# Performance work log

Hardware: AMD Instinct MI355X
Metric: run time of the kernel (lower is better)

## Reference

```python
import jax, jax.numpy as jnp
from jax import lax

D_MODEL = 1024
BATCH = 16
SEQ = 4096
DEPTH = 4

GRID_W = 64
CTX_LEN = 256
N_MOD = 6
EPS = 1e-6
ROPE_BASE = 10000.0
QBLK = 128
NEG_INF = -1e30
A_HEADS = 12
A_NOPE = 64
A_ROPE = 32
A_QK = A_NOPE + A_ROPE
A_V = 64
A_Q_LORA = 256
A_KV_LORA = 128
A_IN = A_Q_LORA + A_KV_LORA + A_ROPE
B_GROUPS = 4
B_GDIM = 64
B_WIDTH = B_GROUPS * B_GDIM
EVEN_IN = A_IN + B_WIDTH
EVEN_MIX = A_HEADS * A_V + B_WIDTH
C_HEADS = 12
C_KV_HEADS = 4
C_GROUP = C_HEADS // C_KV_HEADS
C_HDIM = 64
C_WINDOW = 128
C_QW = C_HEADS * C_HDIM
C_KW = C_KV_HEADS * C_HDIM
D_GROUPS = 4
D_GDIM = 64
D_WIDTH = D_GROUPS * D_GDIM
D_WINDOWS = (2, 4, 8, 16)
ODD_IN = C_QW + 2 * C_KW + D_WIDTH
ODD_MIX = C_QW + D_WIDTH
D_FF = 2816
CONV_W = 3
N_EVEN = (DEPTH + 1) // 2
N_ODD = DEPTH // 2


def rmsnorm(x, g):
    xf = x.astype(jnp.float32)
    y = xf * lax.rsqrt(jnp.mean(xf * xf, axis=-1, keepdims=True) + EPS)
    return (y * g.astype(jnp.float32)).astype(x.dtype)


def modulate(u, shift, scale):
    return u * (1 + scale) + shift


def axial_rope_tables(rows, rot_dim, dtype):
    n_freq = rot_dim // 4
    inv = ROPE_BASE ** (-jnp.arange(n_freq, dtype=jnp.float32) / n_freq)
    row = jnp.broadcast_to(jnp.arange(rows, dtype=jnp.float32)[:, None], (rows, GRID_W)).reshape(-1)
    col = jnp.broadcast_to(jnp.arange(GRID_W, dtype=jnp.float32)[None, :], (rows, GRID_W)).reshape(-1)
    ang = jnp.concatenate([row[:, None] * inv, col[:, None] * inv], axis=-1)
    return jnp.cos(ang).astype(dtype), jnp.sin(ang).astype(dtype)


def apply_rope(x, cos, sin):
    h = x.shape[-1] // 2
    x1, x2 = x[..., :h], x[..., h:]
    cs, sn = cos[None, :, None, :], sin[None, :, None, :]
    return jnp.concatenate([x1 * cs - x2 * sn, x1 * sn + x2 * cs], axis=-1)


def attend_grouped(q, k, v, scale, sink=None):
    s = jnp.einsum('bqkgd,bskd->bkgqs', q, k).astype(jnp.float32) * scale
    if sink is not None:
        sk = jnp.broadcast_to(sink.astype(jnp.float32)[None, :, :, None, None], s.shape[:-1] + (1,))
        s = jnp.concatenate([s, sk], axis=-1)
    p = jax.nn.softmax(s, axis=-1)[..., :k.shape[1]].astype(v.dtype)
    return jnp.einsum('bkgqs,bskd->bqkgd', p, v)


def latent_dense_attention(q, k, v, k_ctx, v_ctx, scale):
    B, L, H, dq = q.shape
    nb = L // QBLK
    n_ctx = k_ctx.shape[1]
    qb = jnp.moveaxis(q.reshape(B, nb, QBLK, H, dq), 1, 0)

    def block(qi):
        s = jnp.concatenate([jnp.einsum('bqhd,bchd->bhqc', qi, k_ctx),
                             jnp.einsum('bqhd,bkhd->bhqk', qi, k)], axis=-1).astype(jnp.float32) * scale
        p = jax.nn.softmax(s, axis=-1).astype(v.dtype)
        return (jnp.einsum('bhqc,bchd->bqhd', p[..., :n_ctx], v_ctx)
                + jnp.einsum('bhqk,bkhd->bqhd', p[..., n_ctx:], v))

    o = lax.map(block, qb)
    return jnp.moveaxis(o, 0, 1).reshape(B, L, -1)


def window_attention(q, k, v, k_ctx, v_ctx, sink, scale):
    B, L = q.shape[:2]
    nb = L // QBLK
    n_ctx = k_ctx.shape[1]
    span = 3 * QBLK
    pad = ((0, 0), (QBLK, QBLK), (0, 0), (0, 0))
    k_pad, v_pad = jnp.pad(k, pad), jnp.pad(v, pad)
    qb = jnp.moveaxis(q.reshape((B, nb, QBLK) + q.shape[2:]), 1, 0)
    rel = jnp.arange(span)[None, :] - QBLK - jnp.arange(QBLK)[:, None]
    band = jnp.abs(rel) <= C_WINDOW
    sink_col = jnp.broadcast_to(sink.astype(jnp.float32)[None, :, :, None, None], (B, C_KV_HEADS, C_GROUP, QBLK, 1))

    def block(args):
        i, qi = args
        start = i * QBLK
        ki = lax.dynamic_slice_in_dim(k_pad, start, span, axis=1)
        vi = lax.dynamic_slice_in_dim(v_pad, start, span, axis=1)
        key_pos = start - QBLK + jnp.arange(span)
        valid = band & ((key_pos >= 0) & (key_pos < L))[None, :]
        s_ctx = jnp.einsum('bqkgd,bckd->bkgqc', qi, k_ctx).astype(jnp.float32) * scale
        s_win = jnp.einsum('bqkgd,bskd->bkgqs', qi, ki).astype(jnp.float32) * scale
        s_win = jnp.where(valid, s_win, NEG_INF)
        p = jax.nn.softmax(jnp.concatenate([s_ctx, s_win, sink_col], axis=-1), axis=-1).astype(v.dtype)
        return (jnp.einsum('bkgqc,bckd->bqkgd', p[..., :n_ctx], v_ctx)
                + jnp.einsum('bkgqs,bskd->bqkgd', p[..., n_ctx:n_ctx + span], vi))

    o = lax.map(block, (jnp.arange(nb), qb))
    return jnp.moveaxis(o, 0, 1).reshape(B, L, C_QW)


def fourier_mix(u, w_f):
    B, L, _ = u.shape
    z = u.reshape(B, L, B_GROUPS, B_GDIM).astype(jnp.float32)
    z = jnp.fft.fft2(z, axes=(1, 3), norm='ortho').real.astype(u.dtype)
    return jnp.einsum('blgc,gcd->blgd', z, w_f).reshape(B, L, B_WIDTH)


def multiscale_pool(u, w_p, p_scale):
    B, L, _ = u.shape
    z = u.reshape(B, L, D_GROUPS, D_GDIM).astype(jnp.float32)
    cs = jnp.concatenate([jnp.zeros((B, 1, D_GROUPS, D_GDIM), jnp.float32), jnp.cumsum(z, axis=1)], axis=1)
    t = jnp.arange(L)[:, None]
    half = jnp.asarray(D_WINDOWS, jnp.int32)[None, :] // 2
    lo = jnp.clip(t - half, 0, L)
    hi = jnp.clip(t + half, 0, L)
    grp = jnp.arange(D_GROUPS)[None, :]
    win_sum = cs[:, hi, grp, :] - cs[:, lo, grp, :]
    mean = win_sum / (hi - lo).astype(jnp.float32)[None, :, :, None]
    pooled = (mean - z).astype(u.dtype)
    y = jnp.einsum('blgc,gcd->blgd', pooled, w_p).reshape(B, L, D_WIDTH)
    return y * p_scale


def mla_keys_values(h, ckv_g, w_ukv, k_g):
    B, L, _ = h.shape
    ckv = h[..., A_Q_LORA:A_Q_LORA + A_KV_LORA]
    k_rope = h[..., A_Q_LORA + A_KV_LORA:A_IN]
    kv = (rmsnorm(ckv, ckv_g) @ w_ukv).reshape(B, L, A_HEADS, A_NOPE + A_V)
    k = jnp.concatenate([kv[..., :A_NOPE], jnp.broadcast_to(k_rope[:, :, None, :], (B, L, A_HEADS, A_ROPE))], axis=-1)
    return rmsnorm(k, k_g), kv[..., A_NOPE:]


def mla_queries(h, cq_g, w_uq, q_g):
    B, L, _ = h.shape
    q = (rmsnorm(h[..., :A_Q_LORA], cq_g) @ w_uq).reshape(B, L, A_HEADS, A_QK)
    return rmsnorm(q, q_g)


def rope_tail(x, cos, sin):
    return jnp.concatenate([x[..., :A_NOPE], apply_rope(x[..., A_NOPE:], cos, sin)], axis=-1)


def even_mixer(u_ctx, u_lat, w_in, cq_g, ckv_g, w_uq, w_ukv, q_g, k_g, w_f, w_out, cos, sin, ctx_out):
    scale = A_QK ** -0.5
    B, L, _ = u_lat.shape
    h_ctx = u_ctx @ w_in
    h_lat = u_lat @ w_in
    k_ctx, v_ctx = mla_keys_values(h_ctx, ckv_g, w_ukv, k_g)
    k_lat, v_lat = mla_keys_values(h_lat, ckv_g, w_ukv, k_g)
    q_lat = rope_tail(mla_queries(h_lat, cq_g, w_uq, q_g), cos, sin)
    k_lat = rope_tail(k_lat, cos, sin)
    o_lat = latent_dense_attention(q_lat, k_lat, v_lat, k_ctx, v_ctx, scale)
    y_lat = jnp.concatenate([o_lat, fourier_mix(h_lat[..., A_IN:], w_f)], axis=-1) @ w_out
    y_ctx = None
    if ctx_out:
        Bc, C, _ = u_ctx.shape
        q_ctx = mla_queries(h_ctx, cq_g, w_uq, q_g)[:, :, :, None, :]
        o_ctx = attend_grouped(q_ctx, k_ctx, v_ctx, scale).reshape(Bc, C, -1)
        y_ctx = jnp.concatenate([o_ctx, fourier_mix(h_ctx[..., A_IN:], w_f)], axis=-1) @ w_out
    return y_ctx, y_lat


def gqa_keys_values(h, k_g):
    B, L, _ = h.shape
    k = rmsnorm(h[..., C_QW:C_QW + C_KW].reshape(B, L, C_KV_HEADS, C_HDIM), k_g)
    v = h[..., C_QW + C_KW:C_QW + 2 * C_KW].reshape(B, L, C_KV_HEADS, C_HDIM)
    return k, v


def gqa_queries(h, q_g):
    B, L, _ = h.shape
    return rmsnorm(h[..., :C_QW].reshape(B, L, C_HEADS, C_HDIM), q_g)


def odd_mixer(u_ctx, u_lat, w_in, q_g, k_g, sink, w_p, p_scale, w_out, cos, sin, ctx_out):
    scale = C_HDIM ** -0.5
    B, L, _ = u_lat.shape
    h_ctx = u_ctx @ w_in
    h_lat = u_lat @ w_in
    k_ctx, v_ctx = gqa_keys_values(h_ctx, k_g)
    k_lat, v_lat = gqa_keys_values(h_lat, k_g)
    q_lat = apply_rope(gqa_queries(h_lat, q_g), cos, sin).reshape(B, L, C_KV_HEADS, C_GROUP, C_HDIM)
    k_lat = apply_rope(k_lat, cos, sin)
    o_lat = window_attention(q_lat, k_lat, v_lat, k_ctx, v_ctx, sink, scale)
    y_lat = jnp.concatenate([o_lat, multiscale_pool(h_lat[..., C_QW + 2 * C_KW:], w_p, p_scale)], axis=-1) @ w_out
    y_ctx = None
    if ctx_out:
        Bc, C, _ = u_ctx.shape
        q_ctx = gqa_queries(h_ctx, q_g).reshape(Bc, C, C_KV_HEADS, C_GROUP, C_HDIM)
        o_ctx = attend_grouped(q_ctx, k_ctx, v_ctx, scale, sink).reshape(Bc, C, C_QW)
        y_ctx = jnp.concatenate([o_ctx, multiscale_pool(h_ctx[..., C_QW + 2 * C_KW:], w_p, p_scale)], axis=-1) @ w_out
    return y_ctx, y_lat


def conv_ffn(u, w_up, conv_w, conv_b, w_down):
    h = u @ w_up
    hp = jnp.pad(h, ((0, 0), (1, 1), (0, 0)))
    h = hp[:, :-2] * conv_w[0] + hp[:, 1:-1] * conv_w[1] + hp[:, 2:] * conv_w[2] + conv_b
    return (jax.nn.silu(h[..., :D_FF]) * h[..., D_FF:]) @ w_down


def setup_inputs(seed: int = 0) -> dict:
    key = jax.random.key(seed)
    ks = iter(jax.random.split(key, 32))
    D = D_MODEL

    def nrm(shape, scale):
        return jax.random.normal(next(ks), shape, jnp.float32) * scale

    def gain(shape):
        return 1.0 + nrm(shape, 0.02)

    return {
        'x': nrm((BATCH, SEQ, D), 1.0),
        'c': nrm((BATCH, D), 1.0),
        'ctx': nrm((BATCH, CTX_LEN, D), 1.0),
        'c_ctx': nrm((D,), 1.0),
        'mod_w': nrm((DEPTH, D, N_MOD * D), 0.5 * D ** -0.5),
        'mod_b': nrm((DEPTH, N_MOD * D), 0.01),
        'norm1_g': gain((DEPTH, D)),
        'norm2_g': gain((DEPTH, D)),
        'mla_w_in': nrm((N_EVEN, D, EVEN_IN), D ** -0.5),
        'mla_cq_g': gain((N_EVEN, A_Q_LORA)),
        'mla_ckv_g': gain((N_EVEN, A_KV_LORA)),
        'mla_w_uq': nrm((N_EVEN, A_Q_LORA, A_HEADS * A_QK), A_Q_LORA ** -0.5),
        'mla_w_ukv': nrm((N_EVEN, A_KV_LORA, A_HEADS * (A_NOPE + A_V)), A_KV_LORA ** -0.5),
        'mla_q_g': gain((N_EVEN, A_QK)),
        'mla_k_g': gain((N_EVEN, A_QK)),
        'fnet_w': nrm((N_EVEN, B_GROUPS, B_GDIM, B_GDIM), B_GDIM ** -0.5),
# ... rest of the reference not shown
```

## Files before the change

### kernel.hip

```cpp
#include <hip/hip_runtime.h>
#include <hip/hip_cooperative_groups.h>
#include <cstdio>
#include <cstdint>
namespace cg = cooperative_groups;

#define REP_NORM 1
#define REP_GIN 1
#define REP_G3 1
#define REP_ATTE 1
#define REP_FNET 1
#define REP_ATTO 1
#define REP_WOUT 1
#define REP_UP 1
#define REP_DN 1
#define REP_P0 1
#define REP_EW 1
#define REP_SYNC 1
#define PROBE_MODE 0
#define REPLOOP(N) int nrep_ = (N); asm volatile("" : "+s"(nrep_)); for (int rep_ = 0; rep_ < nrep_; ++rep_)

constexpr int NB = 16, SEQ = 4096, NCTX = 256, DM = 1024, TB = SEQ + NCTX, T = NB * TB;
constexpr int DFF = 2816, U2B = 4608;
constexpr float EPS = 1e-6f;
constexpr float LOG2E = 1.4426950408889634f;
// ... 48 lines not shown
    for (int o = 1; o < 64; o <<= 1) v += __shfl_xor(v, o);
    return v;
}
__device__ __forceinline__ float half_sum(float v) {
#pragma unroll
    for (int o = 1; o < 32; o <<= 1) v += __shfl_xor(v, o);
    return v;
}

namespace pg8 {
constexpr int BM = 256, BK = 64, HALF = 128, HTB = HALF * BK * 2, STAGE_BYTES = 8 * HTB, NXCD = 8, WGM = 8;
__device__ __forceinline__ int lds_byte(int r, int c) { const int st = (r >> 4) * 2 + (c >> 5), rr = r & 15, cc = c & 31, ob = rr * 64 + cc * 2; return st * 1024 + (ob ^ (((ob >> 9) & 1) << 5)); }
__device__ __forceinline__ void stage_rc(int b, int& R, int& C) { const int st = b / 1024, sb = b % 1024, swz = sb ^ (((sb >> 9) & 1) << 5); R = (st >> 1) * 16 + swz / 64; C = (st & 1) * 32 + (swz % 64) / 2; }
__device__ __forceinline__ int perm32(int rho) { const int n = rho >> 4, i = rho & 15; return 8 * (i >> 2) + 4 * n + (i & 3); }

struct Unit { int pm, pn, arow, brow, orow, ocol, aux, bt; };
struct Gemm { const bf16_t* A; const bf16_t* Bt; int lda, ldb, K; };

template <class Map> struct Order {
    int nM, nN, nwg, G, c; Map map;
    __device__ __forceinline__ void init(int nM_, int nN_, int G_, int c_, const Map& m) { nM = nM_; nN = nN_; nwg = nM * nN; G = G_; c = c_; map = m; }
    __device__ __forceinline__ bool next(int i, Unit& u) const {
        const long L = (long)i * G + c; if (L >= nwg) return false;
        int wgid = (int)L; { const int q = nwg / NXCD, r = nwg % NXCD, xcd = wgid % NXCD, off = wgid / NXCD; wgid = (xcd < r ? xcd * (q + 1) : r * (q + 1) + (xcd - r) * q) + off; }
        const int nig = WGM * nN, gid = wgid / nig, fm = gid * WGM, gsz = (nM - fm) < WGM ? (nM - fm) : WGM;
        u.pm = fm + ((wgid % nig) % gsz); u.pn = (wgid % nig) / gsz; map(u); return true;
    }
};

struct EpiBf16 {
    static constexpr bool PERM = true;
    bf16_t* O0; int ld0; bf16_t* O1; int ld1;
    __device__ __forceinline__ void operator()(const f32x4 (&acc)[2][2][4][2], const Unit& u, int wr, int wc, int fr, int fq, LAS unsigned char*) const {
        bf16_t* base = u.aux ? O1 : O0; const int ldc = u.aux ? ld1 : ld0;
        const int row0 = u.orow + wr * 64 + fr, col0 = u.ocol + wc * 32 + 8 * fq;
#pragma unroll
        for (int ai = 0; ai < 2; ++ai)
#pragma unroll
            for (int m = 0; m < 4; ++m) { bf16_t* rowp = base + (size_t)(row0 + ai * HALF + m * 16) * ldc + col0;
#pragma unroll
                for (int bj = 0; bj < 2; ++bj) { const f32x4 v0 = acc[ai][bj][m][0], v1 = acc[ai][bj][m][1];
                    u32x4 w; w.x = cvt_pk_bf16(v0[0], v0[1]); w.y = cvt_pk_bf16(v0[2], v0[3]); w.z = cvt_pk_bf16(v1[0], v1[1]); w.w = cvt_pk_bf16(v1[2], v1[3]);
                    *(u32x4*)(rowp + bj * HALF) = w; } }
    }
};

struct EpiRes {
    static constexpr bool PERM = false;
    const float* xin; float* xout; const float* cin; float* cout; const float* mods_l; int gidx; float gs;
    __device__ __forceinline__ void operator()(const f32x4 (&acc)[2][2][4][2], const Unit& u, int wr, int wc, int fr, int fq, LAS unsigned char*) const {
        const float* src = u.aux ? cin : xin; float* dst = u.aux ? cout : xout;
        const float* gate = mods_l + (size_t)(u.aux ? 16 : u.bt) * 6144 + gidx * 1024;
        const int row0 = u.orow + wr * 64 + fr, col0 = u.ocol + wc * 32 + 4 * fq;
#pragma unroll
        for (int bj = 0; bj < 2; ++bj)
#pragma unroll
            for (int n = 0; n < 2; ++n) { const int col = col0 + bj * HALF + n * 16; const f32x4 g4 = *(const f32x4*)(gate + col) * gs;
#pragma unroll
                for (int ai = 0; ai < 2; ++ai)
#pragma unroll
                    for (int m = 0; m < 4; ++m) { const size_t off = (size_t)(row0 + ai * HALF + m * 16) * DM + col;
                        const f32x4 x4 = *(const f32x4*)(src + off); *(f32x4*)(dst + off) = x4 + g4 * acc[ai][bj][m][n]; } }
    }
};

__device__ __forceinline__ float dpp_ror1(float v) { return __int_as_float(__builtin_amdgcn_update_dpp(__float_as_int(v), __float_as_int(v), 0x121, 0xf, 0xf, false)); }
__device__ __forceinline__ float dpp_ror15(float v) { return __int_as_float(__builtin_amdgcn_update_dpp(__float_as_int(v), __float_as_int(v), 0x12F, 0xf, 0xf, false)); }
__device__ __forceinline__ float silu_f(float x) { return x * __builtin_amdgcn_rcpf(1.0f + __expf(-x)); }

struct EpiUp {
    static constexpr bool PERM = false;
    bf16_t* Hd; const float* cw; const float* cb;
    __device__ __forceinline__ void operator()(const f32x4 (&acc)[2][2][4][2], const Unit& u, int wr, int wc, int fr, int fq, LAS unsigned char* lds) const {
        LAS float* hal = (LAS float*)(lds + STAGE_BYTES);
        if (fr == 0) {
#pragma unroll
            for (int ai = 0; ai < 2; ++ai)
#pragma unroll
                for (int bj = 0; bj < 2; ++bj)
#pragma unroll
                    for (int n = 0; n < 2; ++n) *(LAS f32x4*)(hal + ((2 * ai + wr) * 2 + 0) * 256 + bj * 128 + wc * 32 + n * 16 + 4 * fq) = acc[ai][bj][0][n];
        }
        if (fr == 15) {
#pragma unroll
            for (int ai = 0; ai < 2; ++ai)
#pragma unroll
                for (int bj = 0; bj < 2; ++bj)
#pragma unroll
                    for (int n = 0; n < 2; ++n) *(LAS f32x4*)(hal + ((2 * ai + wr) * 2 + 1) * 256 + bj * 128 + wc * 32 + n * 16 + 4 * fq) = acc[ai][bj][3][n];
        }
        asm volatile("s_waitcnt lgkmcnt(0)" ::: "memory"); __builtin_amdgcn_s_barrier(); asm volatile("" ::: "memory");
        const int rmin = u.aux ? 0 : 1, rmax = u.bt;
        const f32x4 zero4 = {0.f, 0.f, 0.f, 0.f};
#pragma unroll
        for (int ai = 0; ai < 2; ++ai) {
            const int g = 2 * ai + wr;
#pragma unroll
            for (int n = 0; n < 2; ++n) {
                const int chb = u.ocol + wc * 32 + n * 16 + 4 * fq;
                const int colh = wc * 32 + n * 16 + 4 * fq;
                f32x4 w0[2], w1[2], w2[2], bb[2], uh[2], dh[2];
#pragma unroll
                for (int bj = 0; bj < 2; ++bj) { const int ch = bj * DFF + chb;
                    w0[bj] = *(const f32x4*)(cw + ch); w1[bj] = *(const f32x4*)(cw + 2 * DFF + ch); w2[bj] = *(const f32x4*)(cw + 4 * DFF + ch); bb[bj] = *(const f32x4*)(cb + ch);
                    uh[bj] = zero4; dh[bj] = zero4;
                    if (g > 0) uh[bj] = *(LAS f32x4*)(hal + ((g - 1) * 2 + 1) * 256 + bj * 128 + colh);
                    if (g < 3) dh[bj] = *(LAS f32x4*)(hal + ((g + 1) * 2 + 0) * 256 + bj * 128 + colh); }
#pragma unroll
                for (int m = 0; m < 4; ++m) {
                    f32x4 res[2];
#pragma unroll
                    for (int bj = 0; bj < 2; ++bj) {
                        const f32x4 cur = acc[ai][bj][m][n];
                        const f32x4 prv = m > 0 ? acc[ai][bj][m > 0 ? m - 1 : 0][n] : uh[bj];
                        const f32x4 nxt = m < 3 ? acc[ai][bj][m < 3 ? m + 1 : 3][n] : dh[bj];
                        f32x4 up, dn;
#pragma unroll
                        for (int j = 0; j < 4; ++j) { up[j] = dpp_ror1(fr == 15 ? prv[j] : cur[j]); dn[j] = dpp_ror15(fr == 0 ? nxt[j] : cur[j]); }
                        if (m == 0) { if (fr == 0) up = uh[bj]; }
                        if (m == 3) { if (fr == 15) dn = dh[bj]; }
                        res[bj] = w0[bj] * up + w1[bj] * cur + w2[bj] * dn + bb[bj];
                    }
                    const int r = ai * HALF + wr * 64 + m * 16 + fr;
                    if (r >= rmin && r <= rmax) {
                        const f32x4 gq = res[0], vq = res[1];
                        u32x2 w; w.x = cvt_pk_bf16(silu_f(gq[0]) * vq[0], silu_f(gq[1]) * vq[1]); w.y = cvt_pk_bf16(silu_f(gq[2]) * vq[2], silu_f(gq[3]) * vq[3]);
                        *(u32x2*)(Hd + (size_t)(u.orow + r) * DFF + chb) = w;
                    }
                }
            }
        }
    }
};

template <class Epi, class Sched>
__device__ __forceinline__ void gemm_phase(LAS unsigned char* lds, const Gemm g, const Sched& S, const Epi& E) {
    int tid = threadIdx.x; asm volatile("" : "+v"(tid));
    const int wid = __builtin_amdgcn_readfirstlane(tid >> 6), lane = tid & 63, wr = wid >> 2, wc = wid & 3, fr = lane & 15, fq = lane >> 4;
    int K = g.K, lda_ = g.lda, ldb_ = g.ldb; asm volatile("" : "+s"(K), "+s"(lda_), "+s"(ldb_));
    const int nt = K / BK;
    unsigned voffA[2], voffB[2];
#pragma unroll
    for (int i = 0; i < 2; ++i) { int R, C; stage_rc(tid * 16 + i * 8192, R, C); const int Rb = Epi::PERM ? ((R & ~31) + perm32(R & 31)) : R;
        voffA[i] = (unsigned)(R * lda_ + C) * 2u; voffB[i] = (unsigned)(Rb * ldb_ + C) * 2u; }
    const size_t kstep = (size_t)(BK * 2);
    const size_t hstepA = (size_t)HALF * lda_ * 2, hstepB = (size_t)HALF * ldb_ * 2;
    const unsigned ldsw = (unsigned)wid * 1024u;
    const int aoff = lds_byte(wr * 64 + fr, fq * 8), boff = lds_byte(wc * 32 + fr, fq * 8);
#define PG8_SA(b, h) (((b) * 2 + (h)) * HTB)
#define PG8_SB(b, h) ((4 + (b) * 2 + (h)) * HTB)
#define PG8_STAGE(bufoff, gbase, voff) do { _Pragma("unroll") for (int _i = 0; _i < 2; ++_i) \
        __builtin_amdgcn_global_load_lds((const unsigned*)((const char*)(gbase) + (voff)[_i]), (LAS unsigned*)(lds + (bufoff) + ldsw + _i * 8192), 16, 0, 0); } while (0)
#define PG8_LDA(dst, b, h) do { _Pragma("unroll") for (int m = 0; m < 4; ++m) _Pragma("unroll") for (int k = 0; k < 2; ++k) dst[m][k] = *(const LAS bf16x8*)(lds + PG8_SA(b, h) + aoff + m * 2048 + k * 1024); } while (0)
#define PG8_LDB(dst, b, h) do { _Pragma("unroll") for (int n = 0; n < 2; ++n) _Pragma("unroll") for (int k = 0; k < 2; ++k) dst[n][k] = *(const LAS bf16x8*)(lds + PG8_SB(b, h) + boff + n * 2048 + k * 1024); } while (0)
#define PG8_MMA(ai, bj, At, Bt) do { __builtin_amdgcn_s_setprio(1); _Pragma("unroll") for (int m = 0; m < 4; ++m) _Pragma("unroll") for (int n = 0; n < 2; ++n) _Pragma("unroll") for (int k = 0; k < 2; ++k) \
        acc[ai][bj][m][n] = __builtin_amdgcn_mfma_f32_16x16x32_bf16(Bt[n][k], At[m][k], acc[ai][bj][m][n], 0, 0, 0); __builtin_amdgcn_s_setprio(0); } while (0)
#define PG8_WAIT_V(n) asm volatile("s_waitcnt vmcnt(" #n ")" ::: "memory")
#define PG8_WAIT_L(n) asm volatile("s_waitcnt lgkmcnt(" #n ")" ::: "memory")
#define PG8_BAR __builtin_amdgcn_s_barrier()
#define PG8_SCHED __builtin_amdgcn_sched_barrier(0)
    Unit cur, nxt; int ui = 0;
    if (!S.next(0, cur)) return;
    f32x4 acc[2][2][4][2];
#pragma unroll
    for (int a = 0; a < 2; ++a)
#pragma unroll
        for (int b = 0; b < 2; ++b)
#pragma unroll
            for (int m = 0; m < 4; ++m)
#pragma unroll
                for (int n = 0; n < 2; ++n) acc[a][b][m][n] = (f32x4){0.f, 0.f, 0.f, 0.f};
    bf16x8 At[4][2], B0[2][2], B1[2][2];
    const char* cA = (const char*)g.A + (size_t)cur.arow * lda_ * 2; const char* cB = (const char*)g.Bt + (size_t)cur.brow * ldb_ * 2;
    PG8_STAGE(PG8_SB(0, 0), cB, voffB); PG8_STAGE(PG8_SB(0, 1), cB + hstepB, voffB); PG8_STAGE(PG8_SA(0, 0), cA, voffA); PG8_STAGE(PG8_SA(0, 1), cA + hstepA, voffA);
    if (wr == 1) PG8_BAR;
    PG8_WAIT_V(2); PG8_BAR;
// ... 128 lines not shown
    { auto rr = __builtin_amdgcn_permlane32_swap(__float_as_uint(mx), __float_as_uint(mx), false, false); mx = __builtin_fmaxf(__uint_as_float(rr[0]), __uint_as_float(rr[1])); }
    if (__builtin_expect(__any(mx > 8.0f), 0)) {
        const float dl = mx > 8.0f ? mx : 0.f; mrun += dl;
        const float alpha = __builtin_amdgcn_exp2f(-dl); lsum *= alpha;
#pragma unroll
        for (int r = 0; r < 16; ++r) { sa0[r] -= dl; sa1[r] -= dl; sb0[r] -= dl; sb1[r] -= dl; o0[r] *= alpha; o1[r] *= alpha; }
    }
}
#define VLOAD(dst, j) do { dst[0] = vtr(vb + (j) * 1024); dst[1] = vtr(vb + (j) * 1024 + 512); dst[2] = vtr(vb + 8192 + (j) * 1024); dst[3] = vtr(vb + 8192 + (j) * 1024 + 512); } while (0)
#define PVMMA(src, P_) do { const bf16x8 v0_ = {src[0][0], src[0][1], src[0][2], src[0][3], src[1][0], src[1][1], src[1][2], src[1][3]}, v1_ = {src[2][0], src[2][1], src[2][2], src[2][3], src[3][0], src[3][1], src[3][2], src[3][3]}; \
        const bf16x8 p_ = (P_); o0 = __builtin_amdgcn_mfma_f32_32x32x16_bf16(v0_, p_, o0, 0, 0, 0); o1 = __builtin_amdgcn_mfma_f32_32x32x16_bf16(v1_, p_, o1, 0, 0, 0); } while (0)
__device__ __forceinline__ void attn_softmax_pv(const LAS unsigned char* vb, f32x16& sa0, f32x16& sa1, f32x16& sb0, f32x16& sb1, f32x16& o0, f32x16& o1, float& lsum) {
    v4i16_t vf[2][4];
    VLOAD(vf[0], 0);
    float p0 = 0.f, p1 = 0.f, p2 = 0.f, p3 = 0.f;
    exp4(sa0, 0, p0, p1); exp4(sa0, 4, p2, p3); exp4(sa0, 8, p0, p1); exp4(sa0, 12, p2, p3);
    exp4(sa1, 0, p0, p1); exp4(sa1, 4, p2, p3); exp4(sa1, 8, p0, p1); exp4(sa1, 12, p2, p3);
    VLOAD(vf[1], 1); ATT_SCHED(); PVMMA(vf[0], pack8(sa0, 0)); exp4(sb0, 0, p0, p1); exp4(sb0, 4, p2, p3); ATT_SCHED();
    VLOAD(vf[0], 2); ATT_SCHED(); PVMMA(vf[1], pack8(sa0, 8)); exp4(sb0, 8, p0, p1); exp4(sb0, 12, p2, p3); ATT_SCHED();
    VLOAD(vf[1], 3); ATT_SCHED(); PVMMA(vf[0], pack8(sa1, 0)); exp4(sb1, 0, p0, p1); exp4(sb1, 4, p2, p3); ATT_SCHED();
    VLOAD(vf[0], 4); ATT_SCHED(); PVMMA(vf[1], pack8(sa1, 8)); exp4(sb1, 8, p0, p1); exp4(sb1, 12, p2, p3); ATT_SCHED();
    lsum += (p0 + p1) + (p2 + p3);
    VLOAD(vf[1], 5); ATT_SCHED(); PVMMA(vf[0], pack8(sb0, 0)); ATT_SCHED();
    VLOAD(vf[0], 6); ATT_SCHED(); PVMMA(vf[1], pack8(sb0, 8)); ATT_SCHED();
    VLOAD(vf[1], 7); ATT_SCHED(); PVMMA(vf[0], pack8(sb1, 0)); ATT_SCHED();
    PVMMA(vf[1], pack8(sb1, 8));
}
__device__ __forceinline__ void attn_softmax_keep(f32x16& sa0, f32x16& sa1, f32x16& sb0, f32x16& sb1, bf16x8 (&pw)[8], float& lsum) {
    float p0 = 0.f, p1 = 0.f, p2 = 0.f, p3 = 0.f;
    exp4(sa0, 0, p0, p1); exp4(sa0, 4, p2, p3); exp4(sa0, 8, p0, p1); exp4(sa0, 12, p2, p3); pw[0] = pack8(sa0, 0); pw[1] = pack8(sa0, 8);
    exp4(sa1, 0, p0, p1); exp4(sa1, 4, p2, p3); exp4(sa1, 8, p0, p1); exp4(sa1, 12, p2, p3); pw[2] = pack8(sa1, 0); pw[3] = pack8(sa1, 8);
    exp4(sb0, 0, p0, p1); exp4(sb0, 4, p2, p3); exp4(sb0, 8, p0, p1); exp4(sb0, 12, p2, p3); pw[4] = pack8(sb0, 0); pw[5] = pack8(sb0, 8);
    exp4(sb1, 0, p0, p1); exp4(sb1, 4, p2, p3); exp4(sb1, 8, p0, p1); exp4(sb1, 12, p2, p3); pw[6] = pack8(sb1, 0); pw[7] = pack8(sb1, 8);
    lsum += (p0 + p1) + (p2 + p3);
}
__device__ __forceinline__ void attn_pv_all(const LAS unsigned char* vb, const bf16x8 (&pw)[8], f32x16& o0, f32x16& o1) {
    v4i16_t vf[2][4];
    VLOAD(vf[0], 0);
    VLOAD(vf[1], 1); ATT_SCHED(); PVMMA(vf[0], pw[0]); ATT_SCHED();
    VLOAD(vf[0], 2); ATT_SCHED(); PVMMA(vf[1], pw[1]); ATT_SCHED();
    VLOAD(vf[1], 3); ATT_SCHED(); PVMMA(vf[0], pw[2]); ATT_SCHED();
    VLOAD(vf[0], 4); ATT_SCHED(); PVMMA(vf[1], pw[3]); ATT_SCHED();
    VLOAD(vf[1], 5); ATT_SCHED(); PVMMA(vf[0], pw[4]); ATT_SCHED();
    VLOAD(vf[0], 6); ATT_SCHED(); PVMMA(vf[1], pw[5]); ATT_SCHED();
    VLOAD(vf[1], 7); ATT_SCHED(); PVMMA(vf[0], pw[6]); ATT_SCHED();
    PVMMA(vf[1], pw[7]);
}
#undef VLOAD
#undef PVMMA
#undef ATT_SCHED

template <int DQ, bool WIN, int MODE = 0>
__device__ __forceinline__ void attn_unit(LAS unsigned char* lds, const bf16_t* Qp, int ldq, const bf16_t* Kp, int ldk, const bf16_t* Vp, int ldv, bf16_t* Op,
                                          int n1, int s2, int e2, int q0pos, float m_init, bool has_sink) {
    constexpr int NDK = DQ / 16, CH = DQ / 8, NKC = DQ / 32, KST = DQ * 2 + 16, KBUF = 128 * KST, VBUF = 16384, VOFF = 2 * KBUF;
    int tid = threadIdx.x; asm volatile("" : "+v"(tid));
    const int lane = tid & 63, wid = __builtin_amdgcn_readfirstlane(tid >> 6), l31 = lane & 31, hi = lane >> 5;
    const bool late = wid >= 4;
    bf16x8 qf[NDK];
    { const bf16_t* qrow = Qp + (size_t)(32 * wid + l31) * ldq + 8 * hi;
#pragma unroll
      for (int dk = 0; dk < NDK; ++dk) qf[dk] = *(const bf16x8*)(qrow + 16 * dk); }
    f32x16 o0, o1;
#pragma unroll
    for (int r = 0; r < 16; ++r) { o0[r] = 0.f; o1[r] = 0.f; }
    float mrun = 0.f, lsum = (has_sink && hi == 0) ? __builtin_amdgcn_exp2f(m_init) : 0.f;
    const int qw = q0pos + 32 * wid;
    const int vlane = (4 * hi + ((lane & 15) >> 2)) * 64 + ((lane >> 4) & 1) * 32 + (lane & 3) * 8;
    u32x4 kr[NKC], vr[2];
#define ATT_TILE(i_) ((i_) < n1 ? (i_) : s2 + ((i_) - n1))
#define ATT_LOAD(t) do { const bf16_t* kp_ = Kp + (size_t)(t) * 64 * ldk; const bf16_t* vp_ = Vp + (size_t)(t) * 64 * ldv; \
        _Pragma("unroll") for (int m_ = 0; m_ < NKC; ++m_) { const int c_ = tid + 512 * m_; kr[m_] = *(const GAS u32x4*)(kp_ + (size_t)(c_ / CH) * ldk + (c_ % CH) * 8); } \
        _Pragma("unroll") for (int m_ = 0; m_ < 2; ++m_) { const int c_ = tid + 512 * m_; vr[m_] = *(const GAS u32x4*)(vp_ + (size_t)(c_ >> 3) * ldv + (c_ & 7) * 8); } } while (0)
#define ATT_STORE(kb_, vb_) do { \
        _Pragma("unroll") for (int m_ = 0; m_ < NKC; ++m_) { const int c_ = tid + 512 * m_; *(LAS u32x4*)(lds + (kb_) * KBUF + (c_ / CH) * KST + (c_ % CH) * 16) = kr[m_]; } \
        _Pragma("unroll") for (int m_ = 0; m_ < 2; ++m_) { const int c_ = tid + 512 * m_; *(LAS u32x4*)(lds + VOFF + (vb_) * VBUF + ((c_ & 7) >> 2) * 8192 + (c_ >> 3) * 64 + (c_ & 3) * 16) = vr[m_]; } } while (0)
#define ATT_BAR() asm volatile("s_waitcnt lgkmcnt(0)\n\ts_barrier" ::: "memory")
    const int nst = (n1 + (e2 - s2)) >> 1;
    ATT_LOAD(0); ATT_STORE(0, 0);
    ATT_BAR();
    if (!late) {
        int vcur = 0;
        for (int I = 0; I < nst; ++I) {
            const int t = ATT_TILE(2 * I);
            if (I + 1 < nst) { const int tn = ATT_TILE(2 * I + 2); ATT_LOAD(tn); }
            bool active = true; if (WIN && t >= 4) { const int k0 = (t - 4) * 64; active = (k0 + 127 >= qw - 128) && (k0 <= qw + 31 + 128); }
            const int vnext = vcur == 2 ? 0 : vcur + 1;
            if (active) { f32x16 sa0, sa1, sb0, sb1;
                attn_qk<DQ, WIN>(lds, (I & 1) * KBUF, t, qf, o0, o1, mrun, lsum, sa0, sa1, sb0, sb1, l31, hi, qw);
                attn_softmax_pv(lds + VOFF + vcur * VBUF + vlane, sa0, sa1, sb0, sb1, o0, o1, lsum); }
            if (I + 1 < nst) ATT_STORE((I + 1) & 1, vnext);
            vcur = vnext;
            ATT_BAR();
        }
    } else {
        bf16x8 pw[8]; bool havep = false; int pvoff = 0;
        int vcur = 0;
        for (int I = 0; I < nst; ++I) {
            const int t = ATT_TILE(2 * I);
            if (I + 1 < nst) { const int tn = ATT_TILE(2 * I + 2); ATT_LOAD(tn); }
            bool active = true; if (WIN && t >= 4) { const int k0 = (t - 4) * 64; active = (k0 + 127 >= qw - 128) && (k0 <= qw + 31 + 128); }
            const int vnext = vcur == 2 ? 0 : vcur + 1;
            if (havep) attn_pv_all(lds + VOFF + pvoff + vlane, pw, o0, o1);
            havep = false;
            if (active) { f32x16 sa0, sa1, sb0, sb1;
                attn_qk<DQ, WIN>(lds, (I & 1) * KBUF, t, qf, o0, o1, mrun, lsum, sa0, sa1, sb0, sb1, l31, hi, qw);
                attn_softmax_keep(sa0, sa1, sb0, sb1, pw, lsum); havep = true; pvoff = vcur * VBUF; }
            if (I + 1 < nst) ATT_STORE((I + 1) & 1, vnext);
            vcur = vnext;
            ATT_BAR();
        }
        if (havep) attn_pv_all(lds + VOFF + pvoff + vlane, pw, o0, o1);
    }
    ATT_BAR();
#undef ATT_TILE
// ... 149 lines not shown
        for (int e = 0; e < 8; ++e) ss += x[e] * x[e];
        ss = half_sum(ss);
        const float r_q = rsqrtf(__shfl(ss, 0) * (1.0f / 256.0f) + EPS), r_kv = rsqrtf(__shfl(ss, 32) * (1.0f / 128.0f) + EPS);
#pragma unroll
        for (int rd = 0; rd < 3; ++rd) {
            const int hd = 4 * rd + g16;
            { float y[8], o[8]; unpack8(qv[rd], y); float s2 = 0.f;
#pragma unroll
              for (int e = 0; e < 8; ++e) { y[e] *= r_q; s2 += y[e] * y[e]; }
              s2 += __shfl_xor(s2, 8); s2 += __shfl_xor(s2, 4); s2 += __shfl_xor(s2, 2); s2 += __shfl_xor(s2, 1);
              const float sc = rsqrtf(s2 * (1.0f / 96.0f) + EPS);
#pragma unroll
              for (int e = 0; e < 8; ++e) { y[e] *= sc * qg[e]; o[e] = __shfl_xor(y[e], 2); }
              if (c16 >= 8) {
#pragma unroll
                  for (int e = 0; e < 8; ++e) y[e] = c16 < 10 ? y[e] * cs[e] - o[e] * sn[e] : o[e] * sn[e] + y[e] * cs[e]; }
#pragma unroll
              for (int e = 0; e < 8; ++e) y[e] *= QS;
              if (act) *(u32x4*)(qrow + hd * 128 + 8 * c16) = pack8f(y); }
            { float y[8], o[8]; unpack8(kv[rd], y); float s2 = 0.f; const float pre = c16 < 8 ? r_kv : 1.0f;
#pragma unroll
              for (int e = 0; e < 8; ++e) { y[e] *= pre; s2 += y[e] * y[e]; }
              s2 += __shfl_xor(s2, 8); s2 += __shfl_xor(s2, 4); s2 += __shfl_xor(s2, 2); s2 += __shfl_xor(s2, 1);
              const float sc = rsqrtf(s2 * (1.0f / 96.0f) + EPS);
#pragma unroll
              for (int e = 0; e < 8; ++e) { y[e] *= sc * kg[e]; o[e] = __shfl_xor(y[e], 2); }
              if (c16 >= 8) {
#pragma unroll
                  for (int e = 0; e < 8; ++e) y[e] = c16 < 10 ? y[e] * cs[e] - o[e] * sn[e] : o[e] * sn[e] + y[e] * cs[e]; }
              if (act) *(u32x4*)(Kout + (size_t)R * 1152 + hd * 96 + 8 * c16) = pack8f(y); }
        }
        { float y[8]; unpack8(vv[0], y);
#pragma unroll
          for (int e = 0; e < 8; ++e) y[e] *= r_kv;
          *(u32x4*)(kvrow + (lane >> 3) * 128 + 64 + 8 * (lane & 7)) = pack8f(y);
          if (lane < 32) { unpack8(vv[1], y);
#pragma unroll
              for (int e = 0; e < 8; ++e) y[e] *= r_kv;
              *(u32x4*)(kvrow + ((lane + 64) >> 3) * 128 + 64 + 8 * (lane & 7)) = pack8f(y); } }
    }
}

__device__ __forceinline__ void ew_odd(const Ctx& a, int j, int gw, int ngw, int lane) {
    bf16_t* H = (bf16_t*)(a.ws + WS_H); bf16_t* PO = (bf16_t*)(a.ws + WS_POOL);
    const float QS = 0.125f * LOG2E;
    const f32x2v* ropeT = (const f32x2v*)(a.ws + WS_ROPE_O);
    const int c8 = lane & 7, hl = lane >> 3;
    float qg[8], kg[8];
#pragma unroll
    for (int e = 0; e < 8; ++e) { qg[e] = a.inp(I_WQG)[j * 64 + 8 * c8 + e]; kg[e] = a.inp(I_WKG)[j * 64 + 8 * c8 + e]; }
    for (int R = gw; R < T; R += ngw) {
        const int p = R % TB; const int pos = p - NCTX; const bool lat = pos >= 0;
        bf16_t* hrow = H + (size_t)R * 1536;
        u32x4 qk[2]; qk[0] = *(const u32x4*)(hrow + 8 * lane); qk[1] = *(const u32x4*)(hrow + 512 + 8 * lane);
        float cs[8], sn[8];
#pragma unroll
        for (int e = 0; e < 8; ++e) { cs[e] = 1.f; sn[e] = 0.f; }
        if (lat) {
#pragma unroll
            for (int e = 0; e < 8; ++e) { const f32x2v t = ropeT[pos * 32 + 8 * (c8 & 3) + e]; cs[e] = t.x; sn[e] = t.y; } }
        const int tpos = lat ? pos : p, Ls = lat ? SEQ : NCTX;
        { const int pc = lane & 31, g = pc >> 3, half = 1 << g;
          const int lo = tpos - half < 0 ? 0 : tpos - half, hi = tpos + half > Ls ? Ls : tpos + half;
          float sum[8];
#pragma unroll
          for (int e = 0; e < 8; ++e) sum[e] = 0.f;
          if (lane < 32) {
              for (int tt = lo; tt < hi; ++tt) { float z[8]; unpack8(*(const u32x4*)(hrow + (ptrdiff_t)(tt - tpos) * 1536 + 1280 + 8 * pc), z);
#pragma unroll
                  for (int e = 0; e < 8; ++e) sum[e] += z[e]; }
              const float rc = 1.0f / (float)(hi - lo); float z[8]; unpack8(*(const u32x4*)(hrow + 1280 + 8 * pc), z);
#pragma unroll
              for (int e = 0; e < 8; ++e) sum[e] = sum[e] * rc - z[e];
              *(u32x4*)(PO + (size_t)R * 256 + 8 * pc) = pack8f(sum); } }
#pragma unroll
        for (int rd = 0; rd < 2; ++rd) {
            const int hd = 8 * rd + hl; const bool isq = hd < 12;
            float y[8], o[8]; unpack8(qk[rd], y); float s2 = 0.f;
#pragma unroll
            for (int e = 0; e < 8; ++e) s2 += y[e] * y[e];
            s2 += __shfl_xor(s2, 4); s2 += __shfl_xor(s2, 2); s2 += __shfl_xor(s2, 1);
            const float sc = rsqrtf(s2 * (1.0f / 64.0f) + EPS);
#pragma unroll
            for (int e = 0; e < 8; ++e) { y[e] *= sc * (isq ? qg[e] : kg[e]); o[e] = __shfl_xor(y[e], 4); }
#pragma unroll
            for (int e = 0; e < 8; ++e) y[e] = c8 < 4 ? y[e] * cs[e] - o[e] * sn[e] : o[e] * sn[e] + y[e] * cs[e];
            const float osc = isq ? QS : 1.0f;
#pragma unroll
            for (int e = 0; e < 8; ++e) y[e] *= osc;
            *(u32x4*)(hrow + 512 * rd + 8 * lane) = pack8f(y);
        }
    }
}

#define XB_TMO      128
#define XB_XCNT(j)  (256  + 64 * (j))
#define XB_XSUB(j)  (1280 + 64 * (j))
#define XB_XGEN(j)  (2304 + 64 * (j))
#define XB_TOP      3328
#define XB_TOPGEN   3392
#define XCD_BAR_WORDS 3456
#define XB_SPIN_CAP (1u << 18)
__device__ __forceinline__ unsigned xb_ld(unsigned* p)              { return __hip_atomic_load(p, __ATOMIC_RELAXED, __HIP_MEMORY_SCOPE_AGENT); }
__device__ __forceinline__ unsigned xb_add(unsigned* p, unsigned v) { return __hip_atomic_fetch_add(p, v, __ATOMIC_RELAXED, __HIP_MEMORY_SCOPE_AGENT); }
__device__ __forceinline__ unsigned xb_xcc_id() { return (unsigned)__builtin_amdgcn_s_getreg((3 << 11) | 20) & 0xFu; }
#define XB_SPIN(cond, bar) do { unsigned _sp = 0; while (cond) { __builtin_amdgcn_s_sleep(1); \
    if ((++_sp & 255u) == 0u) { if (xb_ld(&(bar)[XB_TMO])) break; if (_sp > XB_SPIN_CAP) { atomicAdd(&(bar)[XB_TMO], 1u); break; } } } } while (0)
struct XcdBarrier { unsigned* bar; unsigned x; volatile LAS unsigned* st; };
__device__ __forceinline__ XcdBarrier xcd_barrier_post(unsigned* bar, volatile LAS unsigned* st) {
    XcdBarrier b; b.bar = bar; b.x = xb_xcc_id(); b.st = st;
    int tid_ = threadIdx.x; asm volatile("" : "+v"(tid_));
    if (tid_ == 0) (void)xb_add(&bar[XB_XCNT(b.x)], 1u);
    return b;
}
__device__ __forceinline__ void xcd_barrier_complete(unsigned* bar, unsigned x, unsigned& nloc, unsigned& nx) {
    const unsigned G = gridDim.x * gridDim.y * gridDim.z;
    unsigned sum, cnt, mine, sp = 0u;
    for (;;) {
        sum = 0u; cnt = 0u; mine = 0u;
#pragma unroll
        for (unsigned j = 0; j < 16; ++j) { const unsigned c = xb_ld(&bar[XB_XCNT(j)]); sum += c; cnt += (c > 0u) ? 1u : 0u; mine = (j == x) ? c : mine; }
        if (sum == G) break;
        __builtin_amdgcn_s_sleep(1);
        if ((++sp & 255u) == 0u) { if (xb_ld(&bar[XB_TMO])) break; if (sp > XB_SPIN_CAP) { atomicAdd(&bar[XB_TMO], 1u); break; } }
    }
    nloc = mine > 0u ? mine : 1u; nx = cnt > 0u ? cnt : 1u;
}
__device__ __forceinline__ void xcd_barrier(const XcdBarrier& b) {
    asm volatile("s_waitcnt vmcnt(0)" ::: "memory");
    __syncthreads();
    int tid_ = threadIdx.x; asm volatile("" : "+v"(tid_));
    if (tid_ == 0) {
        unsigned* bar = b.bar;
        __builtin_amdgcn_s_waitcnt(0);
        unsigned nloc = b.st[0], nx = b.st[1];
        if (nloc == 0u) { xcd_barrier_complete(bar, b.x, nloc, nx); b.st[0] = nloc; b.st[1] = nx; }
        const unsigned old = xb_add(&bar[XB_XSUB(b.x)], 1u);
        const unsigned gen = old / nloc;
        if (old + 1u == (gen + 1u) * nloc) {
            __builtin_amdgcn_fence(__ATOMIC_RELEASE, "agent");
            asm volatile("s_waitcnt vmcnt(0)" ::: "memory");
            const unsigned og = xb_add(&bar[XB_TOP], 1u);
            const unsigned tg = og / nx;
// ... 113 lines not shown
            PHASE_BEGIN
#ifndef SKIP_G3
                { REPLOOP(REP_G3) {
                { pg8::Gemm g{Hb, (const bf16_t*)(wsl + WS_WUQ) + (size_t)j * 1536 * 256, 768, 256, 256};
                  pg8::Order<pg8::MapStd> S; S.init(T / 256, 6, G, bx, pg8::MapStd{0}); pg8::EpiBf16 E{Qb, 1536, Qb, 1536}; pg8::gemm_phase(lds, g, S, E); }
                { pg8::Gemm g{Hb + 256, (const bf16_t*)(wsl + WS_WUKV) + (size_t)j * 1536 * 128, 768, 128, 128};
                  pg8::Order<pg8::MapStd> S; S.init(T / 256, 6, G, bx, pg8::MapStd{0}); pg8::EpiBf16 E{KVb, 1536, KVb, 1536}; pg8::gemm_phase(lds, g, S, E); }
                { pg8::Gemm g{(const bf16_t*)(wsl + WS_WF) + (size_t)j * 512 * 256, Hb + 416, 256, 768, 256};
                  pg8::Order<pg8::MapZ> S; S.init(2, T / 256, G, bx, pg8::MapZ{}); pg8::EpiBf16 E{ZL, 8192, ZC, 512}; pg8::gemm_phase(lds, g, S, E); }
                } }
#endif
            PHASE_END
            PHASE_BEGIN
#ifndef SKIP_EWE
                ew_even(a, j, gw, ngw, lane);
#endif
            PHASE_END
            PHASE_BEGIN
#ifndef SKIP_ATTE
                const bf16_t* Kb = (const bf16_t*)(wsl + WS_U);
                const int nu = 3072 + (ctx_out ? 192 : 0);
                { REPLOOP(REP_ATTE)
                for (int uid = vcu; uid < nu; uid += G) {
                    if (uid < 3072) { const int bh = uid >> 4, qb = uid & 15, b = bh / 12, h = bh % 12; const size_t base = (size_t)b * TB, qrow = base + NCTX + qb * 256;
                        attn_unit<96, false>(lds, Qb + qrow * 1536 + h * 128, 1536, Kb + base * 1152 + h * 96, 1152, KVb + base * 1536 + h * 128 + 64, 1536, MIX + qrow * DM + h * 64, 68, 0, 0, 0, -1e30f, false); }
                    else { const int bh = uid - 3072, b = bh / 12, h = bh % 12; const size_t base = (size_t)b * TB;
                        attn_unit<96, false>(lds, Qb + base * 1536 + h * 128, 1536, Kb + base * 1152 + h * 96, 1152, KVb + base * 1536 + h * 128 + 64, 1536, MIX + base * DM + h * 64, 4, 0, 0, 0, -1e30f, false); }
                } }
#ifndef SKIP_ATTE_G
                { REPLOOP(REP_FNET) {
                { pg8::Gemm g{DFTL, ZL, 8192, 8192, 8192};
                  pg8::Order<pg8::MapFnetL> S; S.init(256, 1, G, bx, pg8::MapFnetL{}); pg8::EpiBf16 E{MIX, DM, MIX, DM}; pg8::gemm_phase(lds, g, S, E); }
                if (ctx_out) { pg8::Gemm g{DFTC, ZC, 512, 512, 512};
                  pg8::Order<pg8::MapFnetC> S; S.init(16, 1, G, bx, pg8::MapFnetC{}); pg8::EpiBf16 E{MIX, DM, MIX, DM}; pg8::gemm_phase(lds, g, S, E); }
                } }
#endif
#endif
            PHASE_END
        } else {
            PHASE_BEGIN
#ifndef SKIP_EWO
                ew_odd(a, j, gw, ngw, lane);
#endif
            PHASE_END
            PHASE_BEGIN
#ifndef SKIP_ATTO
                const float* sink = a.inp(I_SINK) + j * 12;
                const int nu = 3072 + (ctx_out ? 192 : 0);
                { REPLOOP(REP_ATTO)
                for (int uid = vcu; uid < nu; uid += G) {
                    if (uid < 3072) { const int bh = uid >> 4, qb = uid & 15, b = bh / 12, h = bh % 12, kvh = h / 3; const size_t base = (size_t)b * TB, qrow = base + NCTX + qb * 256;
                        int lt0 = qb * 4 - 2, lt1 = qb * 4 + 6; if (lt0 < 0) lt0 = 0; if (lt1 > 64) lt1 = 64;
                        attn_unit<64, true>(lds, Hb + qrow * 1536 + h * 64, 1536, Hb + base * 1536 + 768 + kvh * 64, 1536, Hb + base * 1536 + 1024 + kvh * 64, 1536, MIX + qrow * DM + h * 64,
                                            4, 4 + lt0, 4 + lt1, qb * 256, sink[h] * LOG2E, true); }
                    else { const int bh = uid - 3072, b = bh / 12, h = bh % 12, kvh = h / 3; const size_t base = (size_t)b * TB;
                        attn_unit<64, true>(lds, Hb + base * 1536 + h * 64, 1536, Hb + base * 1536 + 768 + kvh * 64, 1536, Hb + base * 1536 + 1024 + kvh * 64, 1536, MIX + base * DM + h * 64,
                                            4, 0, 0, 0, sink[h] * LOG2E, true); }
                } }
                { pg8::Gemm g{POOL, (const bf16_t*)(wsl + WS_WP) + (size_t)j * 256 * 256, 256, 256, 256};
                  pg8::Order<pg8::MapStd> S; S.init(T / 256, 1, G, bx, pg8::MapStd{768}); pg8::EpiBf16 E{MIX, DM, MIX, DM}; pg8::gemm_phase(lds, g, S, E); }
#endif
            PHASE_END
        }

        PHASE_BEGIN
#ifndef SKIP_WOUT
            pg8::Gemm g{MIX, (const bf16_t*)(wsl + (even ? WS_WOUTE : WS_WOUTO)) + (size_t)j * DM * DM, DM, DM, DM};
            pg8::Order<pg8::MapRes> S; S.init(ctx_out ? 272 : 256, 4, G, bx, pg8::MapRes{ctx_out ? 1 : 0});
            { REPLOOP(REP_WOUT) { pg8::EpiRes E{rep_ ? (const float*)a.out : xin, a.out, rep_ ? (const float*)hctx : cin, hctx, mods_l, 2, rep_ ? 0.f : 1.f}; pg8::gemm_phase(lds, g, S, E); } }
#endif
        PHASE_END

        PHASE_BEGIN
#ifndef SKIP_NORM2
            { REPLOOP(REP_NORM)
            norm_pass(a.out, hctx, a.inp(I_N2G) + layer * DM, mods_l, 3, 4, U, true, !ctx_out, gw, ngw, lane); }
#endif
        PHASE_END

        PHASE_BEGIN
#ifndef SKIP_UP
            pg8::Gemm g{U, (const bf16_t*)(wsl + WS_WUP), DM, DM, DM};
            pg8::Order<pg8::MapUp> S; S.init(ctx_out ? 288 : 272, 22, G, bx, pg8::MapUp{ctx_out ? 1 : 0});
            pg8::EpiUp E{HID, a.inp(I_CONVW) + (size_t)layer * 3 * 2 * DFF, a.inp(I_CONVB) + (size_t)layer * 2 * DFF}; { REPLOOP(REP_UP) pg8::gemm_phase(lds, g, S, E); }
#endif
        PHASE_END

        PHASE_BEGIN
#ifndef SKIP_DN
            pg8::Gemm g{HID, (const bf16_t*)(wsl + ((layer & 1) ? WS_WDN2 : WS_WDN)), DFF, DFF, DFF};
            pg8::Order<pg8::MapRes> S; S.init(ctx_out ? 272 : 256, 4, G, bx, pg8::MapRes{ctx_out ? 1 : 0});
            { REPLOOP(REP_DN) { pg8::EpiRes E{a.out, a.out, hctx, hctx, mods_l, 5, rep_ ? 0.f : 1.f}; pg8::gemm_phase(lds, g, S, E); } }
            if (layer < 3) {
                const int nfree = (ctx_out && G == 256) ? 192 : G, first = (ctx_out && G == 256) ? 64 : 0;
                if (bx >= first) ffn_weights(a, layer + 1, scr, (bx - first) * 8 + wave, nfree * 8, lane);
            }
#endif
        PHASE_END
    }
#undef PHASE_BEGIN
#undef PHASE_END
#undef U
#undef MIX
#undef Hb
#undef Qb
#undef KVb
#undef ZL
#undef ZC
#undef HID
#undef POOL
// ... 30 lines not shown
```

Baseline: 12.95 ms.

## Fuse Q RMSNorm and RoPE into windowed attention; stage conv weights in LDS

The odd-layer elementwise pass no longer normalises and rotates the Q heads. That work now happens inside the windowed attention unit on the Q fragment after loading, using a precomputed RoPE table. This removes a read-modify-write of the Q region of H, but every query tile does extra normalisation, table lookups and conversion. Separately, the ConvFFN up-projection epilogue stages its conv weights and bias in LDS once per tile, and the residual epilogue writes through buffer stores.

```diff
diff --git a/kernel.hip b/kernel.hip
--- a/kernel.hip
+++ b/kernel.hip
@@ -124,6 +124,7 @@
         const float* src = u.aux ? cin : xin; float* dst = u.aux ? cout : xout;
         const float* gate = mods_l + (size_t)(u.aux ? 16 : u.bt) * 6144 + gidx * 1024;
         const int row0 = u.orow + wr * 64 + fr, col0 = u.ocol + wc * 32 + 4 * fq;
+        const __amdgpu_buffer_rsrc_t rs = __builtin_amdgcn_make_buffer_rsrc((void*)dst, 0, 0x40000000, 0x00020000);
 #pragma unroll
         for (int bj = 0; bj < 2; ++bj)
 #pragma unroll
@@ -132,7 +133,7 @@
                 for (int ai = 0; ai < 2; ++ai)
 #pragma unroll
                     for (int m = 0; m < 4; ++m) { const size_t off = (size_t)(row0 + ai * HALF + m * 16) * DM + col;
-                        const f32x4 x4 = *(const f32x4*)(src + off); *(f32x4*)(dst + off) = x4 + g4 * acc[ai][bj][m][n]; } }
+                        const f32x4 x4 = *(const f32x4*)(src + off); __builtin_amdgcn_raw_buffer_store_b128(__builtin_bit_cast(u32x4, x4 + g4 * acc[ai][bj][m][n]), rs, (unsigned)(off * 4), 0, 16); } }
     }
 };
 
@@ -145,6 +146,11 @@
     bf16_t* Hd; const float* cw; const float* cb;
     __device__ __forceinline__ void operator()(const f32x4 (&acc)[2][2][4][2], const Unit& u, int wr, int wc, int fr, int fq, LAS unsigned char* lds) const {
         LAS float* hal = (LAS float*)(lds + STAGE_BYTES);
+        LAS float* cwl = (LAS float*)(lds + 140288);
+        const int tid_ = (wr * 4 + wc) * 64 + fq * 16 + fr;
+        float cwv[2];
+#pragma unroll
+        for (int q = 0; q < 2; ++q) { const int e = tid_ + 512 * q, t = e >> 8, bj = (e >> 7) & 1, c = e & 127; cwv[q] = t < 3 ? cw[t * (2 * DFF) + bj * DFF + u.ocol + c] : cb[bj * DFF + u.ocol + c]; }
         if (fr == 0) {
 #pragma unroll
             for (int ai = 0; ai < 2; ++ai)
@@ -161,7 +167,9 @@
 #pragma unroll
                     for (int n = 0; n < 2; ++n) *(LAS f32x4*)(hal + ((2 * ai + wr) * 2 + 1) * 256 + bj * 128 + wc * 32 + n * 16 + 4 * fq) = acc[ai][bj][3][n];
         }
+        cwl[tid_] = cwv[0]; cwl[tid_ + 512] = cwv[1];
         asm volatile("s_waitcnt lgkmcnt(0)" ::: "memory"); __builtin_amdgcn_s_barrier(); asm volatile("" ::: "memory");
+        int fr_ = fr, fq_ = fq; asm volatile("" : "+v"(fr_), "+v"(fq_));
         const int rmin = u.aux ? 0 : 1, rmax = u.bt;
         const f32x4 zero4 = {0.f, 0.f, 0.f, 0.f};
 #pragma unroll
@@ -169,12 +177,12 @@
             const int g = 2 * ai + wr;
 #pragma unroll
             for (int n = 0; n < 2; ++n) {
-                const int chb = u.ocol + wc * 32 + n * 16 + 4 * fq;
-                const int colh = wc * 32 + n * 16 + 4 * fq;
+                const int chb = u.ocol + wc * 32 + n * 16 + 4 * fq_;
+                const int colh = wc * 32 + n * 16 + 4 * fq_;
                 f32x4 w0[2], w1[2], w2[2], bb[2], uh[2], dh[2];
 #pragma unroll
-                for (int bj = 0; bj < 2; ++bj) { const int ch = bj * DFF + chb;
-                    w0[bj] = *(const f32x4*)(cw + ch); w1[bj] = *(const f32x4*)(cw + 2 * DFF + ch); w2[bj] = *(const f32x4*)(cw + 4 * DFF + ch); bb[bj] = *(const f32x4*)(cb + ch);
+                for (int bj = 0; bj < 2; ++bj) { const int cl = bj * 128 + colh;
+                    w0[bj] = *(const LAS f32x4*)(cwl + 0 * 256 + cl); w1[bj] = *(const LAS f32x4*)(cwl + 1 * 256 + cl); w2[bj] = *(const LAS f32x4*)(cwl + 2 * 256 + cl); bb[bj] = *(const LAS f32x4*)(cwl + 3 * 256 + cl);
                     uh[bj] = zero4; dh[bj] = zero4;
                     if (g > 0) uh[bj] = *(LAS f32x4*)(hal + ((g - 1) * 2 + 1) * 256 + bj * 128 + colh);
                     if (g < 3) dh[bj] = *(LAS f32x4*)(hal + ((g + 1) * 2 + 0) * 256 + bj * 128 + colh); }
@@ -188,12 +196,12 @@
                         const f32x4 nxt = m < 3 ? acc[ai][bj][m < 3 ? m + 1 : 3][n] : dh[bj];
                         f32x4 up, dn;
 #pragma unroll
-                        for (int j = 0; j < 4; ++j) { up[j] = dpp_ror1(fr == 15 ? prv[j] : cur[j]); dn[j] = dpp_ror15(fr == 0 ? nxt[j] : cur[j]); }
-                        if (m == 0) { if (fr == 0) up = uh[bj]; }
-                        if (m == 3) { if (fr == 15) dn = dh[bj]; }
+                        for (int j = 0; j < 4; ++j) { up[j] = dpp_ror1(fr_ == 15 ? prv[j] : cur[j]); dn[j] = dpp_ror15(fr_ == 0 ? nxt[j] : cur[j]); }
+                        if (m == 0) { if (fr_ == 0) up = uh[bj]; }
+                        if (m == 3) { if (fr_ == 15) dn = dh[bj]; }
                         res[bj] = w0[bj] * up + w1[bj] * cur + w2[bj] * dn + bb[bj];
                     }
-                    const int r = ai * HALF + wr * 64 + m * 16 + fr;
+                    const int r = ai * HALF + wr * 64 + m * 16 + fr_;
                     if (r >= rmin && r <= rmax) {
                         const f32x4 gq = res[0], vq = res[1];
                         u32x2 w; w.x = cvt_pk_bf16(silu_f(gq[0]) * vq[0], silu_f(gq[1]) * vq[1]); w.y = cvt_pk_bf16(silu_f(gq[2]) * vq[2], silu_f(gq[3]) * vq[3]);
@@ -428,7 +436,7 @@
 
 template <int DQ, bool WIN, int MODE = 0>
 __device__ __forceinline__ void attn_unit(LAS unsigned char* lds, const bf16_t* Qp, int ldq, const bf16_t* Kp, int ldk, const bf16_t* Vp, int ldv, bf16_t* Op,
-                                          int n1, int s2, int e2, int q0pos, float m_init, bool has_sink) {
+                                          int n1, int s2, int e2, int q0pos, float m_init, bool has_sink, const float* qgain = nullptr, const f32x2v* ropeT = nullptr, bool qrope = false) {
     constexpr int NDK = DQ / 16, CH = DQ / 8, NKC = DQ / 32, KST = DQ * 2 + 16, KBUF = 128 * KST, VBUF = 16384, VOFF = 2 * KBUF;
     int tid = threadIdx.x; asm volatile("" : "+v"(tid));
     const int lane = tid & 63, wid = __builtin_amdgcn_readfirstlane(tid >> 6), l31 = lane & 31, hi = lane >> 5;
@@ -437,6 +445,30 @@
     { const bf16_t* qrow = Qp + (size_t)(32 * wid + l31) * ldq + 8 * hi;
 #pragma unroll
       for (int dk = 0; dk < NDK; ++dk) qf[dk] = *(const bf16x8*)(qrow + 16 * dk); }
+    if (DQ == 64 && qgain != nullptr) {
+        float y[4][8]; float ss = 0.f;
+#pragma unroll
+        for (int dk = 0; dk < 4; ++dk) { const u32x4 w = __builtin_bit_cast(u32x4, qf[dk < NDK ? dk : 0]);
+#pragma unroll
+            for (int i = 0; i < 4; ++i) { y[dk][2 * i] = bflo(w[i]); y[dk][2 * i + 1] = bfhi(w[i]); ss += y[dk][2 * i] * y[dk][2 * i] + y[dk][2 * i + 1] * y[dk][2 * i + 1]; } }
+        ss += __shfl_xor(ss, 32);
+        const float rn = rsqrtf(ss * (1.0f / 64.0f) + EPS);
+#pragma unroll
+        for (int dk = 0; dk < 4; ++dk)
+#pragma unroll
+            for (int e = 0; e < 8; ++e) y[dk][e] *= rn * qgain[16 * dk + 8 * hi + e];
+        if (qrope) { const int pos = q0pos + 32 * wid + l31;
+#pragma unroll
+            for (int dk = 0; dk < 2; ++dk)
+#pragma unroll
+                for (int e = 0; e < 8; ++e) { const f32x2v t = ropeT[pos * 32 + 16 * dk + 8 * hi + e]; const float x1 = y[dk][e], x2 = y[dk + 2][e]; y[dk][e] = x1 * t.x - x2 * t.y; y[dk + 2][e] = x1 * t.y + x2 * t.x; } }
+        const float QS_ = 0.125f * LOG2E;
+#pragma unroll
+        for (int dk = 0; dk < 4; ++dk) { u32x4 w;
+#pragma unroll
+            for (int i = 0; i < 4; ++i) w[i] = cvt_pk_bf16(y[dk][2 * i] * QS_, y[dk][2 * i + 1] * QS_);
+            if (dk < NDK) qf[dk] = __builtin_bit_cast(bf16x8, w); }
+    }
     f32x16 o0, o1;
 #pragma unroll
     for (int r = 0; r < 16; ++r) { o0[r] = 0.f; o1[r] = 0.f; }
@@ -692,7 +724,7 @@
     for (int R = gw; R < T; R += ngw) {
         const int p = R % TB; const int pos = p - NCTX; const bool lat = pos >= 0;
         bf16_t* hrow = H + (size_t)R * 1536;
-        u32x4 qk[2]; qk[0] = *(const u32x4*)(hrow + 8 * lane); qk[1] = *(const u32x4*)(hrow + 512 + 8 * lane);
+        u32x4 qk[2]; qk[1] = (u32x4){0u, 0u, 0u, 0u}; if (lane >= 32) qk[1] = *(const u32x4*)(hrow + 512 + 8 * lane);
         float cs[8], sn[8];
 #pragma unroll
         for (int e = 0; e < 8; ++e) { cs[e] = 1.f; sn[e] = 0.f; }
@@ -713,22 +745,17 @@
 #pragma unroll
               for (int e = 0; e < 8; ++e) sum[e] = sum[e] * rc - z[e];
               *(u32x4*)(PO + (size_t)R * 256 + 8 * pc) = pack8f(sum); } }
-#pragma unroll
-        for (int rd = 0; rd < 2; ++rd) {
-            const int hd = 8 * rd + hl; const bool isq = hd < 12;
-            float y[8], o[8]; unpack8(qk[rd], y); float s2 = 0.f;
+        if (lane >= 32) {
+            float y[8], o[8]; unpack8(qk[1], y); float s2 = 0.f;
 #pragma unroll
             for (int e = 0; e < 8; ++e) s2 += y[e] * y[e];
             s2 += __shfl_xor(s2, 4); s2 += __shfl_xor(s2, 2); s2 += __shfl_xor(s2, 1);
             const float sc = rsqrtf(s2 * (1.0f / 64.0f) + EPS);
 #pragma unroll
-            for (int e = 0; e < 8; ++e) { y[e] *= sc * (isq ? qg[e] : kg[e]); o[e] = __shfl_xor(y[e], 4); }
+            for (int e = 0; e < 8; ++e) { y[e] *= sc * kg[e]; o[e] = __shfl_xor(y[e], 4); }
 #pragma unroll
             for (int e = 0; e < 8; ++e) y[e] = c8 < 4 ? y[e] * cs[e] - o[e] * sn[e] : o[e] * sn[e] + y[e] * cs[e];
-            const float osc = isq ? QS : 1.0f;
-#pragma unroll
-            for (int e = 0; e < 8; ++e) y[e] *= osc;
-            *(u32x4*)(hrow + 512 * rd + 8 * lane) = pack8f(y);
+            *(u32x4*)(hrow + 512 + 8 * lane) = pack8f(y);
         }
     }
 }
@@ -948,10 +975,10 @@
                     if (uid < 3072) { const int bh = uid >> 4, qb = uid & 15, b = bh / 12, h = bh % 12, kvh = h / 3; const size_t base = (size_t)b * TB, qrow = base + NCTX + qb * 256;
                         int lt0 = qb * 4 - 2, lt1 = qb * 4 + 6; if (lt0 < 0) lt0 = 0; if (lt1 > 64) lt1 = 64;
                         attn_unit<64, true>(lds, Hb + qrow * 1536 + h * 64, 1536, Hb + base * 1536 + 768 + kvh * 64, 1536, Hb + base * 1536 + 1024 + kvh * 64, 1536, MIX + qrow * DM + h * 64,
-                                            4, 4 + lt0, 4 + lt1, qb * 256, sink[h] * LOG2E, true); }
+                                            4, 4 + lt0, 4 + lt1, qb * 256, sink[h] * LOG2E, true, a.inp(I_WQG) + j * 64, (const f32x2v*)(wsl + WS_ROPE_O), true); }
                     else { const int bh = uid - 3072, b = bh / 12, h = bh % 12, kvh = h / 3; const size_t base = (size_t)b * TB;
                         attn_unit<64, true>(lds, Hb + base * 1536 + h * 64, 1536, Hb + base * 1536 + 768 + kvh * 64, 1536, Hb + base * 1536 + 1024 + kvh * 64, 1536, MIX + base * DM + h * 64,
-                                            4, 0, 0, 0, sink[h] * LOG2E, true); }
+                                            4, 0, 0, 0, sink[h] * LOG2E, true, a.inp(I_WQG) + j * 64, (const f32x2v*)(wsl + WS_ROPE_O), false); }
                 } }
                 { pg8::Gemm g{POOL, (const bf16_t*)(wsl + WS_WP) + (size_t)j * 256 * 256, 256, 256, 256};
                   pg8::Order<pg8::MapStd> S; S.init(T / 256, 1, G, bx, pg8::MapStd{768}); pg8::EpiBf16 E{MIX, DM, MIX, DM}; pg8::gemm_phase(lds, g, S, E); }
```

After: 12.84 ms. About the same (-0.8%).
